# Kernel tuning notes

Hardware: AMD Instinct MI355X
Metric: run time of the kernel (lower is better)

## Reference

```python
import jax, jax.numpy as jnp
from jax import lax

D_MODEL = 4096
BATCH = 1
SEQ = 16384
DEPTH = 1

MIX_WIDTH = D_MODEL
POOL_WIDTH = D_MODEL // 4
POOL_WINDOWS = (2, 4, 8, 16)
POOL_GROUPS = len(POOL_WINDOWS)
POOL_GROUP_DIM = POOL_WIDTH // POOL_GROUPS
HEAD_DIM = 128
N_HEADS = (MIX_WIDTH - POOL_WIDTH) // HEAD_DIM
N_KV = 4
HPG = N_HEADS // N_KV
KV_WIDTH = N_KV * HEAD_DIM
ROT_DIM = HEAD_DIM // 4
ROPE_THETA = 500000.0
CMP_LEN = 32
CMP_STRIDE = 16
CMP_HIDDEN = 256
SLC_LEN = 64
SLC_TOPK = 16
WIN = 512
Q_BLOCK = 128
D_FF = 11008
CONV_W = 3
PLE_DIM = 256
EPS = 1e-6
NEG = -1e30
BIG = 1e9
OFF_Q = POOL_WIDTH
OFF_KV = OFF_Q + N_HEADS * HEAD_DIM
OFF_G = OFF_KV + 6 * KV_WIDTH
IN_WIDTH = OFF_G + 3 * N_HEADS


def rms_norm(x, w):
    xf = x.astype(jnp.float32)
    y = xf * lax.rsqrt(jnp.mean(xf * xf, axis=-1, keepdims=True) + EPS)
    return (y * w.astype(jnp.float32)).astype(x.dtype)


def rope_partial(x, pos):
    half = ROT_DIM // 2
    inv = ROPE_THETA ** (-jnp.arange(0, ROT_DIM, 2, dtype=jnp.float32) / ROT_DIM)
    ang = pos.astype(jnp.float32)[..., None] * inv
    cos = jnp.cos(ang)[:, :, None, :].astype(x.dtype)
    sin = jnp.sin(ang)[:, :, None, :].astype(x.dtype)
    x1 = x[..., :half]
    x2 = x[..., half:ROT_DIM]
    return jnp.concatenate([x1 * cos - x2 * sin, x2 * cos + x1 * sin, x[..., ROT_DIM:]], axis=-1)


def masked_softmax(s, mask):
    s = jnp.where(mask, s.astype(jnp.float32), NEG)
    return jax.nn.softmax(s, axis=-1) * mask.astype(jnp.float32)


def pool_mixer(u, w_pool, scale):
    B, S, _ = u.shape
    ug = u.reshape(B, S, POOL_GROUPS, POOL_GROUP_DIM).astype(jnp.float32)
    t1 = jnp.arange(1, S + 1, dtype=jnp.float32)
    outs = []
    for gi, w in enumerate(POOL_WINDOWS):
        ch = ug[:, :, gi]
        c = jnp.cumsum(ch, axis=1)
        prev = jnp.pad(c, ((0, 0), (w, 0), (0, 0)))[:, :S]
        cnt = jnp.minimum(t1, float(w))[None, :, None]
        outs.append((c - prev) / cnt - ch)
    m = jnp.stack(outs, axis=2).astype(u.dtype)
    y = jnp.einsum("bsgc,gcd->bsgd", m, w_pool).reshape(B, S, POOL_WIDTH)
    return y * scale


def compress_blocks(kv, pos_emb, w1, w2):
    B, S = kv.shape[:2]
    n_cmp = (S - CMP_LEN) // CMP_STRIDE + 1
    idx = jnp.arange(n_cmp)[:, None] * CMP_STRIDE + jnp.arange(CMP_LEN)[None, :]
    blocks = kv[:, idx] + pos_emb[None, None, :, None, :]
    blocks = blocks.transpose(0, 1, 3, 2, 4).reshape(B, n_cmp, N_KV, CMP_LEN * HEAD_DIM)
    return jax.nn.gelu(blocks @ w1) @ w2


def nsa_attention(q, k_cmp, v_cmp, k_slc, v_slc, k_win, v_win, gates):
    B, S = q.shape[:2]
    n_cmp = k_cmp.shape[1]
    n_slc = S // SLC_LEN
    topk = min(SLC_TOPK, n_slc)
    r = SLC_LEN // CMP_STRIDE
    c = CMP_LEN // CMP_STRIDE
    scale = HEAD_DIM ** -0.5
    cmp_end = jnp.arange(n_cmp) * CMP_STRIDE + CMP_LEN - 1
    kb = k_slc.reshape(B, n_slc, SLC_LEN, N_KV, HEAD_DIM).transpose(0, 3, 1, 2, 4)
    vb = v_slc.reshape(B, n_slc, SLC_LEN, N_KV, HEAD_DIM).transpose(0, 3, 1, 2, 4)
    kw = jnp.pad(k_win, ((0, 0), (WIN, 0), (0, 0), (0, 0)))
    vw = jnp.pad(v_win, ((0, 0), (WIN, 0), (0, 0), (0, 0)))
    bi = jnp.arange(B)[:, None, None, None]
    gi = jnp.arange(N_KV)[None, :, None, None]
    blk_ids = jnp.arange(n_slc)
    pad_imp = r * n_slc + 4 - n_cmp

    def block(qb):
        s0 = qb * Q_BLOCK
        t = s0 + jnp.arange(Q_BLOCK)
        qx = lax.dynamic_slice_in_dim(q, s0, Q_BLOCK, axis=1).reshape(B, Q_BLOCK, N_KV, HPG, HEAD_DIM)
        s_c = jnp.einsum("bqghd,bngd->bghqn", qx, k_cmp) * scale
        p_c = masked_softmax(s_c, cmp_end[None, :] <= t[:, None])
        o_c = jnp.einsum("bghqn,bngd->bqghd", p_c.astype(v_cmp.dtype), v_cmp)
        imp = jnp.pad(p_c.sum(axis=2), ((0, 0), (0, 0), (0, 0), (0, pad_imp)))
        imp_slc = jnp.zeros(imp.shape[:3] + (n_slc,), jnp.float32)
        for m in range(r):
            for n in range(c):
                o = m + n
                imp_slc = imp_slc + imp[..., o:o + r * n_slc:r]
        cur = (t // SLC_LEN)[:, None]
        jj = blk_ids[None, :]
        forced = (jj == 0) | (jj == cur) | (jj == cur - 1)
        sel = jnp.where(jj > cur, NEG, jnp.where(forced, BIG, imp_slc))
        _, idx = lax.top_k(sel, topk)
        ks = kb[bi, gi, idx].reshape(B, N_KV, Q_BLOCK, topk * SLC_LEN, HEAD_DIM)
        vs = vb[bi, gi, idx].reshape(B, N_KV, Q_BLOCK, topk * SLC_LEN, HEAD_DIM)
        kpos = (idx[..., None] * SLC_LEN + jnp.arange(SLC_LEN)).reshape(B, N_KV, 1, Q_BLOCK, topk * SLC_LEN)
        s_s = jnp.einsum("bqghd,bgqkd->bghqk", qx, ks) * scale
        p_s = masked_softmax(s_s, kpos <= t[None, None, None, :, None])
        o_s = jnp.einsum("bghqk,bgqkd->bqghd", p_s.astype(vs.dtype), vs)
        kband = lax.dynamic_slice_in_dim(kw, s0, WIN + Q_BLOCK, axis=1)
        vband = lax.dynamic_slice_in_dim(vw, s0, WIN + Q_BLOCK, axis=1)
        kp = s0 - WIN + jnp.arange(WIN + Q_BLOCK)
        m_w = (kp[None, :] <= t[:, None]) & (kp[None, :] > t[:, None] - WIN) & (kp[None, :] >= 0)
        s_w = jnp.einsum("bqghd,bkgd->bghqk", qx, kband) * scale
        p_w = masked_softmax(s_w, m_w)
        o_w = jnp.einsum("bghqk,bkgd->bqghd", p_w.astype(vband.dtype), vband)
        g = lax.dynamic_slice_in_dim(gates, s0, Q_BLOCK, axis=1)
        shp = (B, Q_BLOCK, N_HEADS, HEAD_DIM)
        out = (g[..., 0:1] * o_c.reshape(shp) + g[..., 1:2] * o_s.reshape(shp)
               + g[..., 2:3] * o_w.reshape(shp))
        return out.reshape(B, Q_BLOCK, N_HEADS * HEAD_DIM)

    out = lax.map(block, jnp.arange(S // Q_BLOCK))
    return out.transpose(1, 0, 2, 3).reshape(B, S, N_HEADS * HEAD_DIM)


def causal_dwconv(a, w, b):
    S = a.shape[1]
    ap = jnp.pad(a, ((0, 0), (CONV_W - 1, 0), (0, 0)))
    y = b
    for k in range(CONV_W):
        y = y + ap[:, k:k + S] * w[k]
    return y


def setup_inputs(seed: int = 0) -> dict:
    key = jax.random.key(seed)
    ks = jax.random.split(key, 32)

    def nrm(k, shape, s):
        return jax.random.normal(k, shape, jnp.float32) * s

    def gain(k, shape):
        return 1.0 + 0.02 * jax.random.normal(k, shape, jnp.float32)

    L = DEPTH
    return {
        "x": nrm(ks[0], (BATCH, SEQ, D_MODEL), 1.0),
        "p": nrm(ks[1], (DEPTH, BATCH, SEQ, PLE_DIM), 1.0),
        "positions": jnp.broadcast_to(jnp.arange(SEQ, dtype=jnp.int32)[None, :], (BATCH, SEQ)),
        "norm1_w": gain(ks[2], (L, D_MODEL)),
        "w_in": nrm(ks[3], (L, D_MODEL, IN_WIDTH), D_MODEL ** -0.5),
        "w_pool": nrm(ks[4], (L, POOL_GROUPS, POOL_GROUP_DIM, POOL_GROUP_DIM), POOL_GROUP_DIM ** -0.5),
        "pool_scale": gain(ks[5], (L, POOL_WIDTH)),
        "q_norm_w": gain(ks[6], (L, HEAD_DIM)),
        "k_norm_cmp_w": gain(ks[7], (L, HEAD_DIM)),
        "k_norm_slc_w": gain(ks[8], (L, HEAD_DIM)),
        "k_norm_win_w": gain(ks[9], (L, HEAD_DIM)),
        "cmp_pos_k": nrm(ks[10], (L, CMP_LEN, HEAD_DIM), 0.02),
        "cmp_pos_v": nrm(ks[11], (L, CMP_LEN, HEAD_DIM), 0.02),
        "cmp_k_w1": nrm(ks[12], (L, CMP_LEN * HEAD_DIM, CMP_HIDDEN), (CMP_LEN * HEAD_DIM) ** -0.5),
        "cmp_k_w2": nrm(ks[13], (L, CMP_HIDDEN, HEAD_DIM), CMP_HIDDEN ** -0.5),
        "cmp_v_w1": nrm(ks[14], (L, CMP_LEN * HEAD_DIM, CMP_HIDDEN), (CMP_LEN * HEAD_DIM) ** -0.5),
        "cmp_v_w2": nrm(ks[15], (L, CMP_HIDDEN, HEAD_DIM), CMP_HIDDEN ** -0.5),
        "w_o": nrm(ks[16], (L, MIX_WIDTH, D_MODEL), MIX_WIDTH ** -0.5),
        "norm2_w": gain(ks[17], (L, D_MODEL)),
        "w_ffn_in": nrm(ks[18], (L, D_MODEL, 2 * D_FF), D_MODEL ** -0.5),
        "conv_w": nrm(ks[19], (L, CONV_W, D_FF), CONV_W ** -0.5),
        "conv_b": nrm(ks[20], (L, D_FF), 0.01),
        "w_ffn_out": nrm(ks[21], (L, D_FF, D_MODEL), D_FF ** -0.5),
        "w_ple_proj": nrm(ks[22], (L, PLE_DIM, D_MODEL), PLE_DIM ** -0.5),
        "ple_norm_w": gain(ks[23], (L, D_MODEL)),
        "ple_gate_norm_w": gain(ks[24], (L, D_MODEL)),
        "w_ple_gate": nrm(ks[25], (L, D_MODEL, D_MODEL), D_MODEL ** -0.5),
    }


def reference(x, p, positions, norm1_w, w_in, w_pool, pool_scale, q_norm_w, k_norm_cmp_w, k_norm_slc_w,
              k_norm_win_w, cmp_pos_k, cmp_pos_v, cmp_k_w1, cmp_k_w2, cmp_v_w1, cmp_v_w2, w_o, norm2_w,
              w_ffn_in, conv_w, conv_b, w_ffn_out, w_ple_proj, ple_norm_w, ple_gate_norm_w, w_ple_gate):
    B, S, _ = x.shape
    n_cmp = (S - CMP_LEN) // CMP_STRIDE + 1
    cmp_end = jnp.arange(n_cmp) * CMP_STRIDE + CMP_LEN - 1
    pos_cmp = positions[:, cmp_end]
    h = x
    for i in range(DEPTH):
        xn = rms_norm(h, norm1_w[i])
        z = xn @ w_in[i]

        def kv(j):
            return z[..., OFF_KV + j * KV_WIDTH:OFF_KV + (j + 1) * KV_WIDTH].reshape(B, S, N_KV, HEAD_DIM)

        u = z[..., :POOL_WIDTH]
        q = z[..., OFF_Q:OFF_KV].reshape(B, S, N_HEADS, HEAD_DIM)
        q = rope_partial(rms_norm(q, q_norm_w[i]), positions)
        kc = compress_blocks(kv(0), cmp_pos_k[i], cmp_k_w1[i], cmp_k_w2[i])
        kc = rope_partial(rms_norm(kc, k_norm_cmp_w[i]), pos_cmp)
        vc = compress_blocks(kv(1), cmp_pos_v[i], cmp_v_w1[i], cmp_v_w2[i])
        k_s = rope_partial(rms_norm(kv(2), k_norm_slc_w[i]), positions)
        v_s = kv(3)
        k_w = rope_partial(rms_norm(kv(4), k_norm_win_w[i]), positions)
        v_w = kv(5)
        gates = jax.nn.sigmoid(z[..., OFF_G:].astype(jnp.float32)).astype(x.dtype).reshape(B, S, N_HEADS, 3)
        o_attn = nsa_attention(q, kc, vc, k_s, v_s, k_w, v_w, gates)
        o_pool = pool_mixer(u, w_pool[i], pool_scale[i])
        h = h + jnp.concatenate([o_pool, o_attn], axis=-1) @ w_o[i]
        hn = rms_norm(h, norm2_w[i])
        ab = hn @ w_ffn_in[i]
        a = causal_dwconv(ab[..., :D_FF], conv_w[i], conv_b[i])
        h = h + (jax.nn.silu(a) * ab[..., D_FF:]) @ w_ffn_out[i]
        e = rms_norm(p[i] @ w_ple_proj[i], ple_norm_w[i])
        g = jax.nn.sigmoid(rms_norm(h, ple_gate_norm_w[i]) @ w_ple_gate[i])
        h = h + e * g
    return h
```

## Files before the change

### kernel.hip

```cpp
#include <hip/hip_runtime.h>
#include <cstdio>
#include <cstdint>

#ifndef PROBE_DBL
#define PROBE_DBL 0
#endif
#define REP(k) _Pragma("unroll") for (int rep_ = 0; rep_ < 1 + ((PROBE_DBL >> (k)) & 1); ++rep_)
#ifndef SLC16
#define SLC16 1
#endif
#ifndef MK_ONE_LAUNCH
#define MK_ONE_LAUNCH 1
#endif

#define LAS __attribute__((address_space(3)))
typedef unsigned short bf16_t;
typedef short bf16x8 __attribute__((ext_vector_type(8)));
typedef short s16x4 __attribute__((ext_vector_type(4)));
typedef float f32x2 __attribute__((ext_vector_type(2)));
typedef float f32x4 __attribute__((ext_vector_type(4)));
typedef float f32x16 __attribute__((ext_vector_type(16)));
typedef unsigned u32x2 __attribute__((ext_vector_type(2)));
typedef unsigned u32x4 __attribute__((ext_vector_type(4)));
typedef int i32x4 __attribute__((ext_vector_type(4)));
// ... 585 lines not shown
    auto r0 = __builtin_amdgcn_permlane32_swap(a0, b0, false, false); auto r1 = __builtin_amdgcn_permlane32_swap(a1, b1, false, false); \
    u32x4 w = {r0[0], r1[0], r0[1], r1[1]}; OUT = *reinterpret_cast<bf16x8*>(&w); } while (0)
    PK4(p, 0, paA); PK4(p, 8, paB);
#undef PK4
}
template <int KS0, bool WITH_EXP>
__device__ __forceinline__ void pv_half(f32x16* o, int vb, bf16x8 paA, bf16x8 paB, f32x16& px, float off) {
    s16x4 L[2][4], H[2][4];
#pragma unroll
    for (int d0 = 0; d0 < 4; ++d0) { L[0][d0] = tr_read(vb, v_rd_off(d0, KS0, 0)); H[0][d0] = tr_read(vb, v_rd_off(d0, KS0, 1)); }
#pragma unroll
    for (int d0 = 0; d0 < 4; ++d0) { L[1][d0] = tr_read(vb, v_rd_off(d0, KS0 + 1, 0)); H[1][d0] = tr_read(vb, v_rd_off(d0, KS0 + 1, 1)); }
#pragma unroll
    for (int kk = 0; kk < 2; ++kk) {
        const bf16x8 pa = kk == 0 ? paA : paB;
#pragma unroll
        for (int d0 = 0; d0 < 4; ++d0) { const s16x4 l = L[kk][d0], h = H[kk][d0];
            if (WITH_EXP) SBAR();
            o[d0] = __builtin_amdgcn_mfma_f32_32x32x16_bf16(pa, (bf16x8){l[0], l[1], l[2], l[3], h[0], h[1], h[2], h[3]}, o[d0], 0, 0, 0);
            if (WITH_EXP) {
#pragma unroll
                for (int q = 0; q < 2; ++q) { const int r = (kk * 4 + d0) * 2 + q; px[r] = __builtin_amdgcn_exp2f(fmaf(px[r], SM_C, off)); }
                SBAR(); }
        }
    }
}
enum { MODE_CMP = 0, MODE_WIN = 1, MODE_SLC = 2 };
struct AttnArgs {
    const bf16_t* Z; const bf16_t* KC; const bf16_t* VC; const float* G; float* L; float* OACC; bf16_t* MIX; const unsigned* BM; const float* TAB;
};
template <int MODE>
__device__ __forceinline__ void attn_unit(const AttnArgs& a, LAS char* ldsL, int qt, int g, int hp) {
    char* lds = (char*)ldsL;
    const int tid = threadIdx.x, wid = __builtin_amdgcn_readfirstlane(tid >> 6), lane = tid & 63, r32 = lane & 31, hi = lane >> 5;
    float* li_l = (float*)(lds + LDS_XCH) + wid * 64;
    const int t0 = MODE == MODE_SLC ? qt * 40 : qt * 128;
    const int tq_raw = MODE == MODE_SLC ? t0 + wid * 5 + r32 / 6 : t0 + wid * 16 + (r32 & 15);
    const bool rvalid = MODE == MODE_SLC ? (r32 < 30 && tq_raw < S_) : true;
    const int tq = tq_raw < S_ ? tq_raw : S_ - 1;
    const int hq = MODE == MODE_SLC ? g * HPG + r32 % 6 : g * HPG + hp * 2 + (r32 >> 4);
    const int tlast = MODE == MODE_SLC ? ((t0 + 39) < S_ ? (t0 + 39) : S_ - 1) : t0 + 127;
    const bf16_t* Kb; const bf16_t* Vb; long ldk;
    if (MODE == MODE_CMP) { Kb = a.KC + (size_t)g * 1024 * HD; Vb = a.VC + (size_t)g * 1024 * HD; ldk = HD; }
    else if (MODE == MODE_WIN) { Kb = a.Z + OFF_KV + 4 * 512 + g * HD; Vb = a.Z + OFF_KV + 5 * 512 + g * HD; ldk = LDZ; }
    else { Kb = a.Z + OFF_KV + 2 * 512 + g * HD; Vb = a.Z + OFF_KV + 3 * 512 + g * HD; ldk = LDZ; }
    int j0, j1;
    if (MODE == MODE_CMP) { j0 = 0; j1 = (((t0 + 127 - 31) >> 4) >> 6) + 1; }
    else if (MODE == MODE_WIN) { j0 = (t0 - 511) > 0 ? ((t0 - 511) >> 6) : 0; j1 = ((t0 + 127) >> 6) + 1; }
    else { j0 = 0; j1 = (tlast >> 6) + 1; }
    int klo, khi;
    if (MODE == MODE_CMP) { klo = 0; khi = tq >= 31 ? ((tq - 31) >> 4) : -1; }
    else if (MODE == MODE_WIN) { klo = tq - 511; khi = tq; }
    else { klo = 0; khi = rvalid ? tq : -1; }
    float negBC = -a.TAB[512 + (MODE == MODE_CMP ? 0 : (MODE == MODE_SLC ? 1 : 2))];
    bf16x8 qr[8];
    { const bf16_t* Qw = a.Z + (size_t)tq * LDZ + OFF_Q + hq * HD + hi * 8;
#pragma unroll
      for (int d0 = 0; d0 < 8; ++d0) qr[d0] = *reinterpret_cast<const bf16x8*>(Qw + d0 * 16); }
    f32x16 o[4] = {}; float lsum = 0.f;
    unsigned soK[2], soV[2];
#pragma unroll
    for (int i = 0; i < 2; ++i) { const int p = (wid + 8 * i) * 64 + lane;
        { const int row = p >> 4, c = (p & 15) ^ (row & 7); soK[i] = (unsigned)(row * ldk + c * 8) * 2u; }
        { const int sub = p >> 5, within = p & 31, kk = (sub >> 2) * 8 + (within >> 2), c = (sub & 3) * 32 + (within & 3) * 8, k = (kk & ~0xC) | ((kk & 4) << 1) | ((kk & 8) >> 1);
          soV[i] = (unsigned)(k * ldk + c) * 2u; } }
    const int vb0 = (int)(uintptr_t)(LAS char*)ldsL + 16384 + v_rd_base(lane);
#define ISSUE(jt) do { const int _b = ((jt) - j0) & 3; const char* _kp = (const char*)Kb + (size_t)(jt) * KVBLK * ldk * 2; const char* _vp = (const char*)Vb + (size_t)(jt) * KVBLK * ldk * 2; \
    _Pragma("unroll") for (int _i = 0; _i < 2; ++_i) { \
        __builtin_amdgcn_global_load_lds((const unsigned*)(_kp + soK[_i]), (LAS unsigned*)(ldsL + _b * 32768 + (wid + 8 * _i) * 1024), 16, 0, 0); \
        __builtin_amdgcn_global_load_lds((const unsigned*)(_vp + soV[_i]), (LAS unsigned*)(ldsL + _b * 32768 + 16384 + (wid + 8 * _i) * 1024), 16, 0, 0); } } while (0)
    unsigned bmw = 0u;
    if (MODE == MODE_SLC) bmw = a.BM[((size_t)tq * 4 + g) * 8];
    asm volatile("s_waitcnt lgkmcnt(0)" ::: "memory");
    __builtin_amdgcn_s_barrier();
    asm volatile("" ::: "memory");
    ISSUE(j0);
    asm volatile("s_waitcnt vmcnt(4) lgkmcnt(0)" : "+v"(bmw), "+v"(negBC), "+v"(qr[0]), "+v"(qr[1]), "+v"(qr[2]), "+v"(qr[3]), "+v"(qr[4]), "+v"(qr[5]), "+v"(qr[6]), "+v"(qr[7]) :: "memory");
    if (j0 + 1 < j1) ISSUE(j0 + 1); if (j0 + 2 < j1) ISSUE(j0 + 2);
    for (int j = j0; j < j1; ++j) {
        const int buf = (j - j0) & 3;
        if (j + 2 < j1) asm volatile("s_waitcnt vmcnt(8)" ::: "memory"); else if (j + 1 < j1) asm volatile("s_waitcnt vmcnt(4)" ::: "memory"); else asm volatile("s_waitcnt vmcnt(0)" ::: "memory");
        __builtin_amdgcn_s_barrier();
        asm volatile("" ::: "memory");
        if (j + 3 < j1) ISSUE(j + 3);
        int lhi = khi;
        if (MODE == MODE_SLC) { if (!((bmw >> (j & 31)) & 1u)) lhi = -1; }
        const int kb = j * KVBLK;
        const bool l_any = (kb + 63 >= klo) && (kb <= lhi);
        const bool l_full = (kb >= klo) && (kb + 63 <= lhi);
        if (__any(l_any)) {
            f32x16 p0, p1;
            qkt(p0, p1, lds + buf * 32768, qr, r32, hi);
            const bool uni = __all(l_full || !l_any);
            const float off = (uni && !l_any) ? -1.0e30f : negBC;
#pragma unroll
            for (int r = 0; r < 16; ++r) p0[r] = __builtin_amdgcn_exp2f(fmaf(p0[r], SM_C, off));
            if (!uni) {
#pragma unroll
                for (int r = 0; r < 16; ++r) { const int k0i = kb + crow(r, hi); p0[r] = (k0i >= klo && k0i <= lhi) ? p0[r] : 0.f; } }
            float ps = 0.f;
#pragma unroll
            for (int r = 0; r < 16; ++r) ps += p0[r];
            bf16x8 pa0, pa1, pa2, pa3; pack_half(p0, pa0, pa1);
            pv_half<0, true>(o, vb0 + buf * 32768, pa0, pa1, p1, off);
            if (!uni) {
#pragma unroll
                for (int r = 0; r < 16; ++r) { const int k1i = kb + 32 + crow(r, hi); p1[r] = (k1i >= klo && k1i <= lhi) ? p1[r] : 0.f; } }
#pragma unroll
            for (int r = 0; r < 16; ++r) ps += p1[r];
            lsum += ps;
            pack_half(p1, pa2, pa3);
            pv_half<2, false>(o, vb0 + buf * 32768, pa2, pa3, p1, off);
        }
        if (MODE == MODE_SLC) { if (((j + 1) & 31) == 0 && j + 1 < j1) { bmw = a.BM[((size_t)tq * 4 + g) * 8 + ((j + 1) >> 5)]; asm volatile("s_waitcnt vmcnt(0)" : "+v"(bmw) :: "memory"); } }
    }
#undef ISSUE
    lsum += __shfl_xor(lsum, 32);
    const float grow = a.G[(size_t)tq * NGATE + hq * 3 + (MODE == MODE_CMP ? 0 : (MODE == MODE_SLC ? 1 : 2))];
    if (hi == 0) { li_l[r32] = lsum; li_l[32 + r32] = rvalid ? grow : 0.f; }
    if (MODE == MODE_CMP) { if (hi == 0) a.L[(size_t)tq * NH + hq] = lsum; }
    asm volatile("s_waitcnt lgkmcnt(0)" ::: "memory");
#pragma unroll
    for (int hf = 0; hf < 2; ++hf) {
        float gtv[8]; float pvv[8][4];
#pragma unroll
        for (int rr = 0; rr < 8; ++rr) { const int r = hf * 8 + rr;
            const int orow = crow(r, hi); const float lv = li_l[orow]; const float rl = lv > 0.f ? __builtin_amdgcn_rcpf(lv) : 0.f;
            const int t = MODE == MODE_SLC ? t0 + wid * 5 + orow / 6 : t0 + wid * 16 + (orow & 15);
            const int h = MODE == MODE_SLC ? g * HPG + orow % 6 : g * HPG + hp * 2 + (orow >> 4);
            const bool valid = !(MODE == MODE_SLC && (orow >= 30 || t >= S_)); const int tc = valid ? t : 0;
            gtv[rr] = li_l[32 + orow] * rl;
            if (MODE != MODE_CMP) { const float* oa = a.OACC + (size_t)tc * 3072 + h * HD + r32;
#pragma unroll
                for (int d0 = 0; d0 < 4; ++d0) pvv[rr][d0] = oa[d0 * 32]; }
        }
#pragma unroll
        for (int rr = 0; rr < 8; ++rr) { const int r = hf * 8 + rr;
            const int orow = crow(r, hi);
            const int t = MODE == MODE_SLC ? t0 + wid * 5 + orow / 6 : t0 + wid * 16 + (orow & 15);
            const int h = MODE == MODE_SLC ? g * HPG + orow % 6 : g * HPG + hp * 2 + (orow >> 4);
            if (MODE == MODE_SLC && (orow >= 30 || t >= S_)) continue;
            float* oa = a.OACC + (size_t)t * 3072 + h * HD + r32;
#pragma unroll
            for (int d0 = 0; d0 < 4; ++d0) {
                const float v = o[d0][r] * gtv[rr];
                if (MODE == MODE_CMP) oa[d0 * 32] = v;
                else if (MODE == MODE_WIN) oa[d0 * 32] = pvv[rr][d0] + v;
                else a.MIX[(size_t)t * DM + POOLW + h * HD + d0 * 32 + r32] = (bf16_t)(cvt_pk_bf16(pvv[rr][d0] + v, 0.f) & 0xffffu);
            }
        }
    }
}

constexpr int SLC_KIMG = 64 * 272, SLC_BUF = SLC_KIMG + 64 * 288, LDS_SLCX = 4 * SLC_BUF;
static_assert(LDS_SLCX + 3072 <= LDS_MISC, "slc ring overlaps the barrier words");
__device__ __forceinline__ bf16x8 lds_b128(int adr) { return *reinterpret_cast<const LAS bf16x8*>((LAS char*)(unsigned long)(unsigned)adr); }
__device__ __forceinline__ void slc16_unit(const AttnArgs& a, LAS char* ldsL, int ut, int g) {
    char* lds = (char*)ldsL;
    const int tid = threadIdx.x, wid = __builtin_amdgcn_readfirstlane(tid >> 6), lane = tid & 63, fr = lane & 15, fq = lane >> 4;
    float* li_l = (float*)(lds + LDS_SLCX) + wid * 96;
    const int t0 = ut * 48, tlast = (t0 + 47) < S_ ? (t0 + 47) : S_ - 1, j0 = 0, j1 = (tlast >> 6) + 1;
    const bf16_t* Kb = a.Z + OFF_KV + 2 * 512 + g * HD; const long ldk = LDZ;
    int tqb[3]; bool rv[3];
#pragma unroll
    for (int b = 0; b < 3; ++b) { const int tr = t0 + wid * 6 + 2 * b + fr / 6; rv[b] = fr < 12 && tr < S_; tqb[b] = tr < S_ ? tr : S_ - 1; }
    const int hq = g * HPG + fr % 6;
    float negBC = -a.TAB[513];
    bf16x8 qf[3][4];
#pragma unroll
    for (int b = 0; b < 3; ++b) { const bf16_t* qp = a.Z + (size_t)tqb[b] * LDZ + OFF_Q + hq * HD + fq * 8;
#pragma unroll
        for (int ks = 0; ks < 4; ++ks) qf[b][ks] = *reinterpret_cast<const bf16x8*>(qp + ks * 32); }
    f32x4 o[3][8]; float lsum[3];
#pragma unroll
    for (int b = 0; b < 3; ++b) { lsum[b] = 0.f;
#pragma unroll
        for (int c = 0; c < 8; ++c) o[b][c] = (f32x4){0.f, 0.f, 0.f, 0.f}; }
    const int q4 = fr >> 2, p4 = fr & 3, lbase = (int)(uintptr_t)ldsL;
    const int kaddr0 = lbase + fr * 272 + fq * 16;
    const int vaddr0 = lbase + SLC_KIMG + (4 * fq + q4) * 288 + (p4 >> 1) * 16 + (p4 & 1) * 8;
    unsigned so[5]; int ldst[5];
#pragma unroll
    for (int i = 0; i < 5; ++i) { int Pc = wid + 8 * i; if (Pc >= 35) Pc -= 35; const bool isv = Pc >= 17; const int p = (isv ? Pc - 17 : Pc) * 64 + lane;
        int row, ch; if (isv) { row = p / 18; ch = p % 18; } else { row = p / 17; ch = p % 17; } if (ch >= 16) ch = 0;
        so[i] = (unsigned)(row * ldk + ch * 8) * 2u + (isv ? 1024u : 0u);
        ldst[i] = __builtin_amdgcn_readfirstlane(isv ? SLC_KIMG + (Pc - 17) * 1024 : Pc * 1024); }
#define ISSUE16(jt) do { const int _b = ((jt) - j0) & 3; const char* _kp = (const char*)Kb + (size_t)(jt) * KVBLK * ldk * 2; \
    _Pragma("unroll") for (int _i = 0; _i < 5; ++_i) { asm volatile("" : "+v"(so[_i])); \
        __builtin_amdgcn_global_load_lds((const unsigned*)(_kp + so[_i]), (LAS unsigned*)(ldsL + _b * SLC_BUF + ldst[_i]), 16, 0, 0); } } while (0)
    unsigned bmw[3];
#pragma unroll
    for (int b = 0; b < 3; ++b) bmw[b] = a.BM[((size_t)tqb[b] * 4 + g) * 8];
    asm volatile("s_waitcnt lgkmcnt(0)" ::: "memory");
    __builtin_amdgcn_s_barrier();
    asm volatile("" ::: "memory");
    ISSUE16(j0);
    asm volatile("s_waitcnt vmcnt(5) lgkmcnt(0)" : "+v"(bmw[0]), "+v"(bmw[1]), "+v"(bmw[2]), "+v"(negBC), "+v"(qf[0][0]), "+v"(qf[0][1]), "+v"(qf[0][2]), "+v"(qf[0][3]),
                 "+v"(qf[1][0]), "+v"(qf[1][1]), "+v"(qf[1][2]), "+v"(qf[1][3]), "+v"(qf[2][0]), "+v"(qf[2][1]), "+v"(qf[2][2]), "+v"(qf[2][3]) :: "memory");
    if (j0 + 1 < j1) ISSUE16(j0 + 1); if (j0 + 2 < j1) ISSUE16(j0 + 2);
    int kadr = kaddr0, vadr = vaddr0;
    for (int j = j0; j < j1; ++j) {
        const int buf = (j - j0) & 3;
        if (j + 2 < j1) asm volatile("s_waitcnt vmcnt(10)" ::: "memory"); else if (j + 1 < j1) asm volatile("s_waitcnt vmcnt(5)" ::: "memory"); else asm volatile("s_waitcnt vmcnt(0)" ::: "memory");
        __builtin_amdgcn_s_barrier();
        asm volatile("" ::: "memory");
        if (j + 3 < j1) ISSUE16(j + 3);
        const int kb = j * KVBLK;
#define KF16(ks, mt) lds_b128(kadr + 64 * (ks) + 4352 * (mt))
#define TRA(dst, off) asm volatile("ds_read_b64_tr_b16 %0, %1 offset:%2" : "=v"(dst) : "v"(vadr), "n"(off))
#define VLOAD(dst, s, h) _Pragma("unroll") for (int _c = 0; _c < 4; ++_c) { TRA(dst[_c][0], 32 * (4 * (h) + _c) + 9216 * (s)); TRA(dst[_c][1], 32 * (4 * (h) + _c) + 9216 * (s) + 4608); }
#define VWAIT(n, d) asm volatile("s_waitcnt lgkmcnt(" #n ")" : "+v"(d[0][0]), "+v"(d[0][1]), "+v"(d[1][0]), "+v"(d[1][1]), "+v"(d[2][0]), "+v"(d[2][1]), "+v"(d[3][0]), "+v"(d[3][1]))
#define PVMMA(src, pa, h) _Pragma("unroll") for (int _c = 0; _c < 4; ++_c) o[b][4 * (h) + _c] = __builtin_amdgcn_mfma_f32_16x16x32_bf16(pa, \
            (bf16x8){src[_c][0][0], src[_c][0][1], src[_c][0][2], src[_c][0][3], src[_c][1][0], src[_c][1][1], src[_c][1][2], src[_c][1][3]}, o[b][4 * (h) + _c], 0, 0, 0);
#define EXPH(h, pw) { if (uni) { _Pragma("unroll") for (int mt = 2 * (h); mt < 2 * (h) + 2; ++mt) _Pragma("unroll") for (int i = 0; i < 4; ++i) { \
                            const float e_ = __builtin_amdgcn_exp2f(fmaf(acc[mt][i], SM_C, off)); acc[mt][i] = e_; ps += e_; } } \
                      else { asm volatile("" ::: "memory"); _Pragma("unroll") for (int mt = 2 * (h); mt < 2 * (h) + 2; ++mt) _Pragma("unroll") for (int i = 0; i < 4; ++i) { \
                            float e_ = __builtin_amdgcn_exp2f(fmaf(acc[mt][i], SM_C, off)); e_ = (16 * mt + i <= lim4) ? e_ : 0.f; acc[mt][i] = e_; ps += e_; } } \
                      pw.x = cvt_pk_bf16(acc[2 * (h)][0], acc[2 * (h)][1]); pw.y = cvt_pk_bf16(acc[2 * (h)][2], acc[2 * (h)][3]); \
                      pw.z = cvt_pk_bf16(acc[2 * (h) + 1][0], acc[2 * (h) + 1][1]); pw.w = cvt_pk_bf16(acc[2 * (h) + 1][2], acc[2 * (h) + 1][3]); }
#pragma unroll
        for (int b = 0; b < 3; ++b) {
            const bool sel = rv[b] && ((bmw[b] >> (j & 31)) & 1u);
            const int lim = tqb[b] - kb;
            const bool l_any = sel && lim >= 0, l_full = sel && lim >= 63;
            if (__any(l_any)) {
                f32x4 acc[4]; bf16x8 ka[4], kc[4]; s16x4 va[4][2], vc[4][2];
#pragma unroll
                for (int mt = 0; mt < 4; ++mt) ka[mt] = KF16(0, mt);
#pragma unroll
                for (int mt = 0; mt < 4; ++mt) kc[mt] = KF16(1, mt);
                __builtin_amdgcn_sched_barrier(0);
#pragma unroll
                for (int mt = 0; mt < 4; ++mt) acc[mt] = __builtin_amdgcn_mfma_f32_16x16x32_bf16(ka[mt], qf[b][0], (f32x4){0.f, 0.f, 0.f, 0.f}, 0, 0, 0);
#pragma unroll
                for (int mt = 0; mt < 4; ++mt) ka[mt] = KF16(2, mt);
                __builtin_amdgcn_sched_barrier(0);
#pragma unroll
                for (int mt = 0; mt < 4; ++mt) acc[mt] = __builtin_amdgcn_mfma_f32_16x16x32_bf16(kc[mt], qf[b][1], acc[mt], 0, 0, 0);
#pragma unroll
                for (int mt = 0; mt < 4; ++mt) kc[mt] = KF16(3, mt);
                __builtin_amdgcn_sched_barrier(0);
#pragma unroll
                for (int mt = 0; mt < 4; ++mt) acc[mt] = __builtin_amdgcn_mfma_f32_16x16x32_bf16(ka[mt], qf[b][2], acc[mt], 0, 0, 0);
                __builtin_amdgcn_sched_barrier(0);
#pragma unroll
                for (int mt = 0; mt < 4; ++mt) acc[mt] = __builtin_amdgcn_mfma_f32_16x16x32_bf16(kc[mt], qf[b][3], acc[mt], 0, 0, 0);
                __builtin_amdgcn_sched_barrier(0);
                VLOAD(va, 0, 0)
                VLOAD(vc, 0, 1)
                const bool uni = __all(l_full || !l_any);
                const float off = (uni && !l_any) ? -1.0e30f : negBC;
                const int lim4 = l_any ? lim - 4 * fq : -1;
                float ps = 0.f;
                u32x4 pw0, pw1;
                EXPH(0, pw0)
                const bf16x8 pa0 = *reinterpret_cast<bf16x8*>(&pw0);
                __builtin_amdgcn_sched_barrier(0);
                VWAIT(8, va);
                PVMMA(va, pa0, 0)
                __builtin_amdgcn_sched_barrier(0);
                VLOAD(va, 1, 0)
                VWAIT(8, vc);
                PVMMA(vc, pa0, 1)
                __builtin_amdgcn_sched_barrier(0);
                VLOAD(vc, 1, 1)
                EXPH(1, pw1)
                const bf16x8 pa1 = *reinterpret_cast<bf16x8*>(&pw1);
                lsum[b] += ps;
                __builtin_amdgcn_sched_barrier(0);
                VWAIT(8, va);
                PVMMA(va, pa1, 0)
                __builtin_amdgcn_sched_barrier(0);
                VWAIT(0, vc);
                PVMMA(vc, pa1, 1)
                __builtin_amdgcn_sched_barrier(0);
            }
        }
#undef TRA
#undef VWAIT
#undef EXPH
#undef KF16
#undef VLOAD
#undef PVMMA
        if (((j + 1) & 31) == 0 && j + 1 < j1) {
#pragma unroll
            for (int b = 0; b < 3; ++b) bmw[b] = a.BM[((size_t)tqb[b] * 4 + g) * 8 + ((j + 1) >> 5)];
            asm volatile("s_waitcnt vmcnt(0)" : "+v"(bmw[0]), "+v"(bmw[1]), "+v"(bmw[2]) :: "memory"); }
        { const int step = buf == 3 ? -3 * SLC_BUF : SLC_BUF; kadr += step; vadr += step; asm volatile("" : "+v"(kadr), "+v"(vadr)); }
    }
#undef ISSUE16
    float grow[3];
#pragma unroll
    for (int b = 0; b < 3; ++b) grow[b] = a.G[(size_t)tqb[b] * NGATE + hq * 3 + 1];
#pragma unroll
    for (int b = 0; b < 3; ++b) { float ls = lsum[b]; ls += __shfl_xor(ls, 16); ls += __shfl_xor(ls, 32);
        if (fq == 0) { li_l[b * 32 + fr] = ls; li_l[b * 32 + 16 + fr] = rv[b] ? grow[b] : 0.f; } }
    asm volatile("s_waitcnt lgkmcnt(0)" ::: "memory");
#pragma unroll
    for (int b = 0; b < 3; ++b) {
        float pv_[4][8]; float gtv[4];
#pragma unroll
        for (int i = 0; i < 4; ++i) { const int q = 4 * fq + i; const float lv = li_l[b * 32 + q]; gtv[i] = li_l[b * 32 + 16 + q] * (lv > 0.f ? __builtin_amdgcn_rcpf(lv) : 0.f);
            const int t = t0 + wid * 6 + 2 * b + q / 6, h = g * HPG + q % 6; const bool valid = q < 12 && t < S_; const int tc = valid ? t : 0;
            const float* oa = a.OACC + (size_t)tc * 3072 + h * HD + fr;
#pragma unroll
            for (int c = 0; c < 8; ++c) pv_[i][c] = oa[c * 16]; }
#pragma unroll
        for (int i = 0; i < 4; ++i) { const int q = 4 * fq + i; const int t = t0 + wid * 6 + 2 * b + q / 6, h = g * HPG + q % 6;
            if (q >= 12 || t >= S_) continue;
            bf16_t* mp = a.MIX + (size_t)t * DM + POOLW + h * HD + fr;
#pragma unroll
            for (int c = 0; c < 8; ++c) mp[c * 16] = (bf16_t)(cvt_pk_bf16(pv_[i][c] + o[b][c][i] * gtv[i], 0.f) & 0xffffu); }
    }
}

__device__ __forceinline__ void imp_task(const AttnArgs& a, float* IMPP, float* IMPF, int tqi, int g) {
    const int lane = threadIdx.x & 63, fr = lane & 15, fq = lane >> 4;
    const int t = tqi * 16 + fr;
    const int tmax = tqi * 16 + 15;
    if (tmax < 31) return;
    const int lim = t >= 31 ? ((t - 31) >> 4) : -1;
    const int nstep = ((((tmax - 31) >> 4) >> 6) + 1) * 4;
    const float negBC = -a.TAB[512];
    bf16x8 qf[HPG][4]; float rl[HPG];
#pragma unroll
    for (int h = 0; h < HPG; ++h) {
        const bf16_t* qp = a.Z + (size_t)t * LDZ + OFF_Q + (g * HPG + h) * HD + fq * 8;
#pragma unroll
        for (int ks = 0; ks < 4; ++ks) qf[h][ks] = *reinterpret_cast<const bf16x8*>(qp + ks * 32);
        const float lv = a.L[(size_t)t * NH + g * HPG + h]; rl[h] = lv > 0.f ? 1.0f / lv : 0.f;
    }
    const bf16_t* kbase = a.KC + (size_t)g * 1024 * HD + (size_t)fr * HD + fq * 8;
    bf16x8 kf[4], kn[4], kn2[4];
#pragma unroll
    for (int ks = 0; ks < 4; ++ks) { kf[ks] = *reinterpret_cast<const bf16x8*>(kbase + ks * 32); kn[ks] = *reinterpret_cast<const bf16x8*>(kbase + (size_t)(nstep > 1 ? 1 : 0) * 16 * HD + ks * 32); }
    float* op = IMPP + ((size_t)t * 4 + g) * 256 + fq; float* of = IMPF + ((size_t)t * 4 + g) * 256 + fq;
    for (int st = 0; st < nstep; ++st) {
        const int sn = (st + 2 < nstep) ? st + 2 : nstep - 1;
#pragma unroll
        for (int ks = 0; ks < 4; ++ks) kn2[ks] = *reinterpret_cast<const bf16x8*>(kbase + (size_t)sn * 16 * HD + ks * 32);
        f32x4 imp4 = {0.f, 0.f, 0.f, 0.f};
        const int n0 = st * 16 + fq * 4;
#pragma unroll
        for (int h = 0; h < HPG; ++h) {
            f32x4 acc = {0.f, 0.f, 0.f, 0.f};
#pragma unroll
            for (int ks = 0; ks < 4; ++ks) acc = __builtin_amdgcn_mfma_f32_16x16x32_bf16(kf[ks], qf[h][ks], acc, 0, 0, 0);
#pragma unroll
            for (int i = 0; i < 4; ++i) { const float e = __builtin_amdgcn_exp2f(fmaf(acc[i], SM_C, negBC)) * rl[h]; imp4[i] += (n0 + i <= lim) ? e : 0.f; }
        }
        op[st * 4] = imp4[0] + 2.0f * (imp4[1] + imp4[2] + imp4[3]);
        of[st * 4] = imp4[0];
#pragma unroll
        for (int ks = 0; ks < 4; ++ks) { kf[ks] = kn[ks]; kn[ks] = kn2[ks]; }
    }
}

__device__ __forceinline__ void topk_load(const float* IMPP, const float* IMPF, int t, int g, f32x4& pp, f32x4& ff) {
    const int lane = threadIdx.x & 63, cur = t >> 6, jb = lane * 4;
    pp = (f32x4){0.f, 0.f, 0.f, 0.f}; ff = pp;
    if (cur > 15 && jb <= cur) { const size_t base = ((size_t)t * 4 + g) * 256; pp = *(const f32x4*)(IMPP + base + jb); ff = *(const f32x4*)(IMPF + base + jb); }
}
__device__ __forceinline__ void topk_task(const f32x4 pp, const f32x4 ff, unsigned* BM, int t, int g) {
    const int lane = threadIdx.x & 63;
    const int cur = t >> 6;
    unsigned nib = 0u;
    if (cur <= 15) { const int jb = lane * 4;
#pragma unroll
        for (int c = 0; c < 4; ++c) if (jb + c <= cur) nib |= 1u << c; }
    else {
        const int jb = lane * 4;
        unsigned key[4];
        {
            float fnext = __shfl_down(ff[0], 1);
            if (lane == 63) fnext = 0.f;
            const float v0 = pp[0] + ff[1], v1 = pp[1] + ff[2], v2 = pp[2] + ff[3], v3 = pp[3] + fnext;
            key[0] = (jb + 0 >= 1 && jb + 0 <= cur - 2) ? __float_as_uint(fmaxf(v0, 0.f)) + 1u : 0u;
            key[1] = (jb + 1 >= 1 && jb + 1 <= cur - 2) ? __float_as_uint(fmaxf(v1, 0.f)) + 1u : 0u;
            key[2] = (jb + 2 >= 1 && jb + 2 <= cur - 2) ? __float_as_uint(fmaxf(v2, 0.f)) + 1u : 0u;
            key[3] = (jb + 3 >= 1 && jb + 3 <= cur - 2) ? __float_as_uint(fmaxf(v3, 0.f)) + 1u : 0u;
        }
        unsigned prefix = 0u; bool exact = false;
        for (int b = 30; b >= 0; --b) {
            const unsigned trial = prefix | (1u << b);
            const int cnt = __popcll(__ballot(key[0] >= trial)) + __popcll(__ballot(key[1] >= trial)) + __popcll(__ballot(key[2] >= trial)) + __popcll(__ballot(key[3] >= trial));
            if (cnt >= 13) { prefix = trial; if (cnt == 13) { exact = true; break; } }
        }
#pragma unroll
        for (int c = 0; c < 4; ++c) if (exact ? (key[c] >= prefix) : (key[c] > prefix)) nib |= 1u << c;
        if (!exact) {
            int need = 13 - (__popcll(__ballot(key[0] > prefix)) + __popcll(__ballot(key[1] > prefix)) + __popcll(__ballot(key[2] > prefix)) + __popcll(__ballot(key[3] > prefix)));
            unsigned tie = 0u;
#pragma unroll
            for (int c = 0; c < 4; ++c) if (key[c] == prefix) tie |= 1u << c;
            for (int guard = 0; need > 0 && guard < 16; ++guard) {
                const unsigned long long any = __ballot(tie != 0u);
                if (any == 0ull) break;
                const int L = __builtin_ctzll(any);
                if (lane == L) { const unsigned low = tie & (0u - tie); nib |= low; tie ^= low; }
                --need;
            }
        }
        if (lane == 0) nib |= 1u;
        if (lane == (cur >> 2)) nib |= 1u << (cur & 3);
        if (lane == ((cur - 1) >> 2)) nib |= 1u << ((cur - 1) & 3);
    }
    unsigned x = nib << (4 * (lane & 7));
    x |= __shfl_xor(x, 1); x |= __shfl_xor(x, 2); x |= __shfl_xor(x, 4);
    if ((lane & 7) == 0) BM[((size_t)t * 4 + g) * 8 + (lane >> 3)] = x;
}
#undef KSWZ
}

template <bool FFN_REMAP = false>
__device__ __forceinline__ void convT(const float* __restrict__ src0, int K, int N, bf16_t* __restrict__ dst, int ldd, LAS float* tile, int bid, int nb, int Nfull = 0, int n0 = 0) {
    const float* __restrict__ src = src0 + n0; if (Nfull == 0) Nfull = N;
    const int tid = threadIdx.x, tk = K >> 6, tn = (N + 63) >> 6, total = tk * tn;
    const int r = tid >> 4, c4 = (tid & 15) * 4;
    f32x4 v[2] = {{0.f, 0.f, 0.f, 0.f}, {0.f, 0.f, 0.f, 0.f}}, vn[2];
    if (bid < total) { const int nti = bid % tn, kti = bid / tn, ng = nti * 64 + c4;
#pragma unroll
        for (int h = 0; h < 2; ++h) if (ng < N) v[h] = *(const f32x4*)(src + (size_t)(kti * 64 + r + h * 32) * Nfull + ng); }
    for (int idx = bid; idx < total; idx += nb) {
        const int nti = idx % tn, kti = idx / tn;
#pragma unroll
        for (int h = 0; h < 2; ++h) { LAS float* tp = tile + (r + h * 32) * 65 + c4; tp[0] = v[h][0]; tp[1] = v[h][1]; tp[2] = v[h][2]; tp[3] = v[h][3]; }
        {
            const int nx = idx + nb; vn[0] = (f32x4){0.f, 0.f, 0.f, 0.f}; vn[1] = vn[0];
            if (nx < total) { const int nti2 = nx % tn, kti2 = nx / tn, ng2 = nti2 * 64 + c4;
#pragma unroll
                for (int h = 0; h < 2; ++h) if (ng2 < N) vn[h] = *(const f32x4*)(src + (size_t)(kti2 * 64 + r + h * 32) * Nfull + ng2); } }
        __syncthreads();
        const int n = tid >> 3, k8 = (tid & 7) * 8, ngl = nti * 64 + n;
        float e[8];
#pragma unroll
        for (int i = 0; i < 8; ++i) e[i] = tile[(k8 + i) * 65 + n];
        if (ngl < N) { u32x4 w; w.x = cvt_pk_bf16(e[0], e[1]); w.y = cvt_pk_bf16(e[2], e[3]); w.z = cvt_pk_bf16(e[4], e[5]); w.w = cvt_pk_bf16(e[6], e[7]);
            int drow = ngl; if (FFN_REMAP) { const int up = ngl >= DFF ? 1 : 0, f = ngl - up * DFF; drow = (f >> 7) * 256 + up * 128 + (f & 127); }
            *(u32x4*)(dst + (size_t)drow * ldd + kti * 64 + k8) = w; }
        __syncthreads();
        v[0] = vn[0]; v[1] = vn[1];
    }
}
__device__ __forceinline__ void convT8(const float* __restrict__ src0, int K, int N, unsigned char* __restrict__ dst, int ldd, float scale, LAS float* tile, int bid, int nb, int Nfull = 0, int n0 = 0) {
    const float* __restrict__ src = src0 + n0; if (Nfull == 0) Nfull = N;
    const int tid = threadIdx.x, tk = K >> 6, tn = (N + 63) >> 6, total = tk * tn;
// ... 394 lines not shown
```

Measured before the change: 7.150 ms.

## Repack selected-block K/V LDS staging and barrier once per two blocks

Changes the shared-memory image of each staged selected-attention K/V block from 64 padded rows to 16 padded four-row slices. This lets each thread issue 4 direct-to-LDS loads with simple affine addresses instead of 5 loads whose addresses needed divisions. The ring now refills two blocks at a time behind a single wait-all-and-barrier every other iteration, which cuts barrier count but gives a shallower, burstier prefetch. Per-row query indices are recomputed from one base register instead of kept in an array, to lower register pressure. The new padding also changes LDS bank-conflict behaviour for the K fragment and transposed V reads.

```diff
diff --git a/kernel.hip b/kernel.hip
--- a/kernel.hip
+++ b/kernel.hip
@@ -761,7 +761,7 @@
     }
 }
 
-constexpr int SLC_KIMG = 64 * 272, SLC_BUF = SLC_KIMG + 64 * 288, LDS_SLCX = 4 * SLC_BUF;
+constexpr int SLC_KPS = 1040, SLC_VPS = 1056, SLC_KIMG = 16 * SLC_KPS, SLC_BUF = SLC_KIMG + 16 * SLC_VPS, LDS_SLCX = 4 * SLC_BUF;
 static_assert(LDS_SLCX + 3072 <= LDS_MISC, "slc ring overlaps the barrier words");
 __device__ __forceinline__ bf16x8 lds_b128(int adr) { return *reinterpret_cast<const LAS bf16x8*>((LAS char*)(unsigned long)(unsigned)adr); }
 __device__ __forceinline__ void slc16_unit(const AttnArgs& a, LAS char* ldsL, int ut, int g) {
@@ -770,14 +770,16 @@
     float* li_l = (float*)(lds + LDS_SLCX) + wid * 96;
     const int t0 = ut * 48, tlast = (t0 + 47) < S_ ? (t0 + 47) : S_ - 1, j0 = 0, j1 = (tlast >> 6) + 1;
     const bf16_t* Kb = a.Z + OFF_KV + 2 * 512 + g * HD; const long ldk = LDZ;
-    int tqb[3]; bool rv[3];
-#pragma unroll
-    for (int b = 0; b < 3; ++b) { const int tr = t0 + wid * 6 + 2 * b + fr / 6; rv[b] = fr < 12 && tr < S_; tqb[b] = tr < S_ ? tr : S_ - 1; }
+    const int tq0 = t0 + wid * 6 + fr / 6;
+    bool rv[3];
+#pragma unroll
+    for (int b = 0; b < 3; ++b) rv[b] = fr < 12 && tq0 + 2 * b < S_;
+#define TQC(b) ((tq0 + 2 * (b)) < S_ ? (tq0 + 2 * (b)) : S_ - 1)
     const int hq = g * HPG + fr % 6;
     float negBC = -a.TAB[513];
     bf16x8 qf[3][4];
 #pragma unroll
-    for (int b = 0; b < 3; ++b) { const bf16_t* qp = a.Z + (size_t)tqb[b] * LDZ + OFF_Q + hq * HD + fq * 8;
+    for (int b = 0; b < 3; ++b) { const bf16_t* qp = a.Z + (size_t)TQC(b) * LDZ + OFF_Q + hq * HD + fq * 8;
 #pragma unroll
         for (int ks = 0; ks < 4; ++ks) qf[b][ks] = *reinterpret_cast<const bf16x8*>(qp + ks * 32); }
     f32x4 o[3][8]; float lsum[3];
@@ -786,38 +788,34 @@
 #pragma unroll
         for (int c = 0; c < 8; ++c) o[b][c] = (f32x4){0.f, 0.f, 0.f, 0.f}; }
     const int q4 = fr >> 2, p4 = fr & 3, lbase = (int)(uintptr_t)ldsL;
-    const int kaddr0 = lbase + fr * 272 + fq * 16;
-    const int vaddr0 = lbase + SLC_KIMG + (4 * fq + q4) * 288 + (p4 >> 1) * 16 + (p4 & 1) * 8;
-    unsigned so[5]; int ldst[5];
-#pragma unroll
-    for (int i = 0; i < 5; ++i) { int Pc = wid + 8 * i; if (Pc >= 35) Pc -= 35; const bool isv = Pc >= 17; const int p = (isv ? Pc - 17 : Pc) * 64 + lane;
-        int row, ch; if (isv) { row = p / 18; ch = p % 18; } else { row = p / 17; ch = p % 17; } if (ch >= 16) ch = 0;
-        so[i] = (unsigned)(row * ldk + ch * 8) * 2u + (isv ? 1024u : 0u);
-        ldst[i] = __builtin_amdgcn_readfirstlane(isv ? SLC_KIMG + (Pc - 17) * 1024 : Pc * 1024); }
-#define ISSUE16(jt) do { const int _b = ((jt) - j0) & 3; const char* _kp = (const char*)Kb + (size_t)(jt) * KVBLK * ldk * 2; \
-    _Pragma("unroll") for (int _i = 0; _i < 5; ++_i) { asm volatile("" : "+v"(so[_i])); \
-        __builtin_amdgcn_global_load_lds((const unsigned*)(_kp + so[_i]), (LAS unsigned*)(ldsL + _b * SLC_BUF + ldst[_i]), 16, 0, 0); } } while (0)
+    const int kaddr0 = lbase + fr * SLC_KPS + fq * 16;
+    const int vaddr0 = lbase + SLC_KIMG + (4 * fq + q4) * SLC_VPS + (p4 >> 1) * 16 + (p4 & 1) * 8;
+    unsigned so0 = (unsigned)((wid + 16 * (lane >> 4)) * ldk + (lane & 15) * 8) * 2u;
+#define ISSUE16(jt) do { const int _b = ((jt) - j0) & 3; const char* _kp = (const char*)Kb + (size_t)(jt) * KVBLK * ldk * 2; asm volatile("" : "+v"(so0)); \
+    _Pragma("unroll") for (int _i = 0; _i < 4; ++_i) \
+        __builtin_amdgcn_global_load_lds((const unsigned*)(_kp + (_i >> 1) * 1024 + (_i & 1) * (8 * ldk * 2) + so0), \
+            (LAS unsigned*)(ldsL + _b * SLC_BUF + ((_i >> 1) ? SLC_KIMG + (wid + 8 * (_i & 1)) * SLC_VPS : (wid + 8 * (_i & 1)) * SLC_KPS)), 16, 0, 0); } while (0)
     unsigned bmw[3];
 #pragma unroll
-    for (int b = 0; b < 3; ++b) bmw[b] = a.BM[((size_t)tqb[b] * 4 + g) * 8];
+    for (int b = 0; b < 3; ++b) bmw[b] = a.BM[((size_t)TQC(b) * 4 + g) * 8];
     asm volatile("s_waitcnt lgkmcnt(0)" ::: "memory");
     __builtin_amdgcn_s_barrier();
     asm volatile("" ::: "memory");
-    ISSUE16(j0);
-    asm volatile("s_waitcnt vmcnt(5) lgkmcnt(0)" : "+v"(bmw[0]), "+v"(bmw[1]), "+v"(bmw[2]), "+v"(negBC), "+v"(qf[0][0]), "+v"(qf[0][1]), "+v"(qf[0][2]), "+v"(qf[0][3]),
+    ISSUE16(j0); if (j0 + 1 < j1) ISSUE16(j0 + 1);
+    asm volatile("s_waitcnt vmcnt(0) lgkmcnt(0)" : "+v"(bmw[0]), "+v"(bmw[1]), "+v"(bmw[2]), "+v"(negBC), "+v"(qf[0][0]), "+v"(qf[0][1]), "+v"(qf[0][2]), "+v"(qf[0][3]),
                  "+v"(qf[1][0]), "+v"(qf[1][1]), "+v"(qf[1][2]), "+v"(qf[1][3]), "+v"(qf[2][0]), "+v"(qf[2][1]), "+v"(qf[2][2]), "+v"(qf[2][3]) :: "memory");
-    if (j0 + 1 < j1) ISSUE16(j0 + 1); if (j0 + 2 < j1) ISSUE16(j0 + 2);
     int kadr = kaddr0, vadr = vaddr0;
     for (int j = j0; j < j1; ++j) {
         const int buf = (j - j0) & 3;
-        if (j + 2 < j1) asm volatile("s_waitcnt vmcnt(10)" ::: "memory"); else if (j + 1 < j1) asm volatile("s_waitcnt vmcnt(5)" ::: "memory"); else asm volatile("s_waitcnt vmcnt(0)" ::: "memory");
-        __builtin_amdgcn_s_barrier();
-        asm volatile("" ::: "memory");
-        if (j + 3 < j1) ISSUE16(j + 3);
+        if ((j & 1) == 0) {
+            asm volatile("s_waitcnt vmcnt(0)" ::: "memory");
+            __builtin_amdgcn_s_barrier();
+            asm volatile("" ::: "memory");
+            if (j + 2 < j1) ISSUE16(j + 2); if (j + 3 < j1) ISSUE16(j + 3); }
         const int kb = j * KVBLK;
-#define KF16(ks, mt) lds_b128(kadr + 64 * (ks) + 4352 * (mt))
+#define KF16(ks, mt) lds_b128(kadr + 64 * (ks) + 256 * (mt))
 #define TRA(dst, off) asm volatile("ds_read_b64_tr_b16 %0, %1 offset:%2" : "=v"(dst) : "v"(vadr), "n"(off))
-#define VLOAD(dst, s, h) _Pragma("unroll") for (int _c = 0; _c < 4; ++_c) { TRA(dst[_c][0], 32 * (4 * (h) + _c) + 9216 * (s)); TRA(dst[_c][1], 32 * (4 * (h) + _c) + 9216 * (s) + 4608); }
+#define VLOAD(dst, s, h) _Pragma("unroll") for (int _c = 0; _c < 4; ++_c) { TRA(dst[_c][0], 32 * (4 * (h) + _c) + 512 * (s)); TRA(dst[_c][1], 32 * (4 * (h) + _c) + 512 * (s) + 256); }
 #define VWAIT(n, d) asm volatile("s_waitcnt lgkmcnt(" #n ")" : "+v"(d[0][0]), "+v"(d[0][1]), "+v"(d[1][0]), "+v"(d[1][1]), "+v"(d[2][0]), "+v"(d[2][1]), "+v"(d[3][0]), "+v"(d[3][1]))
 #define PVMMA(src, pa, h) _Pragma("unroll") for (int _c = 0; _c < 4; ++_c) o[b][4 * (h) + _c] = __builtin_amdgcn_mfma_f32_16x16x32_bf16(pa, \
             (bf16x8){src[_c][0][0], src[_c][0][1], src[_c][0][2], src[_c][0][3], src[_c][1][0], src[_c][1][1], src[_c][1][2], src[_c][1][3]}, o[b][4 * (h) + _c], 0, 0, 0);
@@ -830,7 +828,7 @@
 #pragma unroll
         for (int b = 0; b < 3; ++b) {
             const bool sel = rv[b] && ((bmw[b] >> (j & 31)) & 1u);
-            const int lim = tqb[b] - kb;
+            const int lim = tq0 + 2 * b - kb;
             const bool l_any = sel && lim >= 0, l_full = sel && lim >= 63;
             if (__any(l_any)) {
                 f32x4 acc[4]; bf16x8 ka[4], kc[4]; s16x4 va[4][2], vc[4][2];
@@ -893,14 +891,14 @@
 #undef PVMMA
         if (((j + 1) & 31) == 0 && j + 1 < j1) {
 #pragma unroll
-            for (int b = 0; b < 3; ++b) bmw[b] = a.BM[((size_t)tqb[b] * 4 + g) * 8 + ((j + 1) >> 5)];
+            for (int b = 0; b < 3; ++b) bmw[b] = a.BM[((size_t)TQC(b) * 4 + g) * 8 + ((j + 1) >> 5)];
             asm volatile("s_waitcnt vmcnt(0)" : "+v"(bmw[0]), "+v"(bmw[1]), "+v"(bmw[2]) :: "memory"); }
         { const int step = buf == 3 ? -3 * SLC_BUF : SLC_BUF; kadr += step; vadr += step; asm volatile("" : "+v"(kadr), "+v"(vadr)); }
     }
 #undef ISSUE16
     float grow[3];
 #pragma unroll
-    for (int b = 0; b < 3; ++b) grow[b] = a.G[(size_t)tqb[b] * NGATE + hq * 3 + 1];
+    for (int b = 0; b < 3; ++b) grow[b] = a.G[(size_t)TQC(b) * NGATE + hq * 3 + 1];
 #pragma unroll
     for (int b = 0; b < 3; ++b) { float ls = lsum[b]; ls += __shfl_xor(ls, 16); ls += __shfl_xor(ls, 32);
         if (fq == 0) { li_l[b * 32 + fr] = ls; li_l[b * 32 + 16 + fr] = rv[b] ? grow[b] : 0.f; } }
```

Measured after the change: 7.083 ms. No clear change (-0.9%).
